# Kernel tuning notes

Measured on AMD Instinct MI355X. Metric: run time of the kernel, lower is better.

## Reference

```python
import numpy as np
import jax
import jax.numpy as jnp
from jax import lax

D_MODEL = 1024
BATCH = 8
SEQ = 2048
DEPTH = 2

CTX_LEN = 256
GRID_W = 64
MIX_DIM = D_MODEL
HEAD_DIM = 64
NA_DIM = MIX_DIM // 2
NA_HEADS = NA_DIM // HEAD_DIM
NA_WIN_ROWS = 8
NA_WIN_COLS = 16
POOL_DIM = MIX_DIM // 4
POOL_WINDOWS = (2, 4, 8, 16)
POOL_GROUPS = len(POOL_WINDOWS)
POOL_GROUP_DIM = POOL_DIM // POOL_GROUPS
ML_DIM = MIX_DIM // 4
ML_HEADS = ML_DIM // HEAD_DIM
ML_CHUNK = 64
ML_CONV_W = 5
ML_N_GATES = 4 * ML_HEADS
IN_COLS = 3 * NA_DIM + POOL_DIM + 4 * ML_DIM + ML_N_GATES
PEER_KEYS = 128
PEER_EXPERTS = PEER_KEYS * PEER_KEYS
PEER_HEADS = 8
PEER_TOPK = 16
PEER_DKEY = 256
PEER_BLOCK = 128
ROPE_BASE = 10000.0
EPS = 1e-6


def _rms(x, g):
    xf = x.astype(jnp.float32)
    y = xf * lax.rsqrt(jnp.mean(xf * xf, axis=-1, keepdims=True) + EPS)
    return (y * g.astype(jnp.float32)).astype(x.dtype)


def _heads(u, n_heads):
    return u.reshape(u.shape[:-1] + (n_heads, HEAD_DIM))


def _split_cols(p):
    sizes = (NA_DIM, NA_DIM, NA_DIM, POOL_DIM, ML_DIM, ML_DIM, ML_DIM, ML_DIM, ML_N_GATES)
    offs = np.cumsum(sizes)[:-1].tolist()
    return jnp.split(p, offs, axis=-1)


def _na_latent(q, k, v, k_ctx, v_ctx, rpb):
    B, S, H, d = q.shape
    R = S // GRID_W
    KR = min(NA_WIN_ROWS, R)
    qg = q.reshape(B, R, GRID_W, H, d)
    kg = k.reshape(B, R, GRID_W, H, d)
    vg = v.reshape(B, R, GRID_W, H, d)
    r = jnp.arange(R)
    r0 = jnp.clip(r - KR // 2, 0, R - KR)
    rows = r0[:, None] + jnp.arange(KR)[None, :]
    k_strip = kg[:, rows]
    v_strip = vg[:, rows]
    cq = jnp.arange(GRID_W)
    c0 = jnp.clip(cq - NA_WIN_COLS // 2, 0, GRID_W - NA_WIN_COLS)
    in_win = (cq[None, :] >= c0[:, None]) & (cq[None, :] < c0[:, None] + NA_WIN_COLS)
    br = rows - r[:, None] + (NA_WIN_ROWS - 1)
    bc = jnp.clip(cq[None, :] - cq[:, None] + (NA_WIN_COLS - 1), 0, 2 * NA_WIN_COLS - 2)
    bias = rpb[:, br[:, None, :, None], bc[None, :, None, :]]
    bias = jnp.transpose(bias, (1, 0, 2, 3, 4)).astype(jnp.float32)
    scale = HEAD_DIM ** -0.5
    s_win = jnp.einsum('brwhd,brkxhd->brhwkx', qg, k_strip).astype(jnp.float32) * scale + bias
    s_win = jnp.where(in_win[:, None, :], s_win, -jnp.inf).reshape(B, R, H, GRID_W, KR * GRID_W)
    s_ctx = jnp.einsum('brwhd,bchd->brhwc', qg, k_ctx).astype(jnp.float32) * scale
    p = jax.nn.softmax(jnp.concatenate([s_win, s_ctx], axis=-1), axis=-1).astype(v.dtype)
    p_win = p[..., :KR * GRID_W].reshape(B, R, H, GRID_W, KR, GRID_W)
    p_ctx = p[..., KR * GRID_W:]
    o = jnp.einsum('brhwkx,brkxhd->brwhd', p_win, v_strip) + jnp.einsum('brhwc,bchd->brwhd', p_ctx, v_ctx)
    return o.reshape(B, S, H * d)


def _na_context(q, k, v):
    s = jnp.einsum('bqhd,bkhd->bhqk', q, k).astype(jnp.float32) * HEAD_DIM ** -0.5
    p = jax.nn.softmax(s, axis=-1).astype(v.dtype)
    o = jnp.einsum('bhqk,bkhd->bqhd', p, v)
    return o.reshape(o.shape[:2] + (NA_DIM,))


def _pool_mix(u, pool_w, pool_scale):
    B, T, _ = u.shape
    ug = u.reshape(B, T, POOL_GROUPS, POOL_GROUP_DIM)
    csum = jnp.concatenate([jnp.zeros((B, 1, POOL_GROUPS, POOL_GROUP_DIM), jnp.float32),
                            jnp.cumsum(ug.astype(jnp.float32), axis=1)], axis=1)
    t = jnp.arange(T)
    outs = []
    for gi, w in enumerate(POOL_WINDOWS):
        lo = jnp.clip(t - w // 2, 0, T - 1)
        hi = jnp.clip(t + (w - w // 2 - 1), 0, T - 1)
        total = csum[:, hi + 1, gi] - csum[:, lo, gi]
        cnt = (hi - lo + 1).astype(jnp.float32)[None, :, None]
        outs.append(total / cnt)
    pooled = jnp.stack(outs, axis=2).astype(u.dtype) - ug
    mixed = jnp.einsum('btgc,gcd->btgd', pooled, pool_w)
    return mixed.reshape(B, T, POOL_DIM) * pool_scale


def _dwconv(u, w):
    C = u.shape[-1]
    return lax.conv_general_dilated(u, w[:, None, :].astype(u.dtype), window_strides=(1,), padding='SAME',
                                    dimension_numbers=('NWC', 'WIO', 'NWC'), feature_group_count=C)


def _axial_rope(T):
    t = jnp.arange(T)
    row = (t // GRID_W).astype(jnp.float32)
    col = (t % GRID_W).astype(jnp.float32)
    nf = HEAD_DIM // 4
    inv = ROPE_BASE ** (-jnp.arange(nf, dtype=jnp.float32) / nf)
    ang = jnp.stack([row[:, None] * inv, col[:, None] * inv], axis=1)
    return jnp.cos(ang), jnp.sin(ang)


def _apply_rope(x, cos, sin):
    xs = x.reshape(x.shape[:-1] + (2, 2, HEAD_DIM // 4))
    a, b = xs[..., 0, :], xs[..., 1, :]
    out = jnp.stack([a * cos - b * sin, a * sin + b * cos], axis=-2)
    return out.reshape(x.shape)


def _mlstm_inputs(uq, uk, uv, ug, conv_w, gate_b, rope):
    qk = jax.nn.silu(_dwconv(jnp.concatenate([uq, uk], axis=-1), conv_w))
    q, k = jnp.split(qk, 2, axis=-1)
    to_h = lambda u: jnp.moveaxis(_heads(u, ML_HEADS).astype(jnp.float32), 2, 1)
    q, k, v = to_h(q), to_h(k), to_h(uv)
    if rope is not None:
        q = _apply_rope(q, *rope)
        k = _apply_rope(k, *rope)
    k = k * HEAD_DIM ** -0.5
    g = ug.astype(jnp.float32) + gate_b.astype(jnp.float32)
    g = jnp.moveaxis(g.reshape(g.shape[:2] + (4, ML_HEADS)), (2, 3), (0, 2))
    gates = (g[0], jax.nn.log_sigmoid(g[1]), g[2], jax.nn.log_sigmoid(g[3]))
    return q, k, v, gates


def _mlstm_chunked(q, k, v, log_i, log_f, state):
    B, H, T, d = q.shape
    L = min(ML_CHUNK, T)
    nc = T // L

    def chunks(a):
        return jnp.moveaxis(a.reshape(a.shape[:2] + (nc, L) + a.shape[3:]), 2, 0)

    lower = jnp.tril(jnp.ones((L, L), dtype=bool))

    def step(carry, inp):
        C, n, m = carry
        qc, kc, vc, ic, fc = inp
        b = jnp.cumsum(fc, axis=-1)
        log_d = jnp.where(lower, b[..., :, None] - b[..., None, :] + ic[..., None, :], -jnp.inf)
        inter = b + m[..., None]
        m_t = jnp.maximum(inter, jnp.max(log_d, axis=-1))
        w_intra = jnp.einsum('bhtd,bhsd->bhts', qc, kc) * jnp.exp(log_d - m_t[..., None])
        w_inter = jnp.exp(inter - m_t)
        num = jnp.einsum('bhts,bhsd->bhtd', w_intra, vc) + w_inter[..., None] * jnp.einsum('bhtd,bhde->bhte', qc, C)
        den = jnp.sum(w_intra, axis=-1) + w_inter * jnp.einsum('bhtd,bhd->bht', qc, n)
        h = num / jnp.maximum(jnp.abs(den), jnp.exp(-m_t))[..., None]
        b_last = b[..., -1]
        log_w = b_last[..., None] - b + ic
        m_new = jnp.maximum(b_last + m, jnp.max(log_w, axis=-1))
        w_s = jnp.exp(log_w - m_new[..., None])
        decay = jnp.exp(b_last + m - m_new)
        C_new = decay[..., None, None] * C + jnp.einsum('bhs,bhsd,bhse->bhde', w_s, kc, vc)
        n_new = decay[..., None] * n + jnp.einsum('bhs,bhsd->bhd', w_s, kc)
        return (C_new, n_new, m_new), h

    state, h = lax.scan(step, state, (chunks(q), chunks(k), chunks(v), chunks(log_i), chunks(log_f)))
    return jnp.moveaxis(h, 0, 2).reshape(B, H, T, d), state


def _mlstm_out(h, uo, norm_g):
    hf = h * lax.rsqrt(jnp.mean(h * h, axis=-1, keepdims=True) + EPS)
    hf = jnp.moveaxis(hf, 1, 2).reshape(h.shape[0], h.shape[2], ML_DIM)
    return (hf * norm_g.astype(jnp.float32)).astype(uo.dtype) * jax.nn.sigmoid(uo)


def _token_mix(xn, hn, w_in, ml_gate_b, na_q_g, na_k_g, na_rpb, pool_w, pool_scale, ml_conv, ml_norm_g,
               need_ctx_out):
    lq, lk, lv, lpool, lmq, lmk, lmv, lmo, lmg = _split_cols(xn @ w_in)
    cq, ck, cv, cpool, cmq, cmk, cmv, cmo, cmg = _split_cols(hn @ w_in)
    qn = lambda u: _rms(_heads(u, NA_HEADS), na_q_g)
    kn = lambda u: _rms(_heads(u, NA_HEADS), na_k_g)
    k_ctx, v_ctx = kn(ck), _heads(cv, NA_HEADS)
    na_lat = _na_latent(qn(lq), kn(lk), _heads(lv, NA_HEADS), k_ctx, v_ctx, na_rpb)
    pool_lat = _pool_mix(lpool, pool_w, pool_scale)
    T = xn.shape[1]
    ql, kl, vl, gl = _mlstm_inputs(lmq, lmk, lmv, lmg, ml_conv, ml_gate_b, _axial_rope(T))
    qc, kc, vc, gc = _mlstm_inputs(cmq, cmk, cmv, cmg, ml_conv, ml_gate_b, None)
    B = xn.shape[0]
    zero = (jnp.zeros((B, ML_HEADS, HEAD_DIM, HEAD_DIM), jnp.float32),
            jnp.zeros((B, ML_HEADS, HEAD_DIM), jnp.float32),
            jnp.zeros((B, ML_HEADS), jnp.float32))
    fl = lambda a: jnp.flip(a, axis=2)
    h_cf, st_f = _mlstm_chunked(qc, kc, vc, gc[0], gc[1], zero)
    h_cb, st_b = _mlstm_chunked(fl(qc), fl(kc), fl(vc), fl(gc[2]), fl(gc[3]), zero)
    h_lf, _ = _mlstm_chunked(ql, kl, vl, gl[0], gl[1], st_f)
    h_lb, _ = _mlstm_chunked(fl(ql), fl(kl), fl(vl), fl(gl[2]), fl(gl[3]), st_b)
    ml_lat = _mlstm_out(h_lf + fl(h_lb), lmo, ml_norm_g)
    y_lat = jnp.concatenate([na_lat, pool_lat, ml_lat], axis=-1)
    if not need_ctx_out:
        return y_lat, None
    na_ctx = _na_context(qn(cq), k_ctx, v_ctx)
    pool_ctx = _pool_mix(cpool, pool_w, pool_scale)
    ml_ctx = _mlstm_out(h_cf + fl(h_cb), cmo, ml_norm_g)
    y_ctx = jnp.concatenate([na_ctx, pool_ctx, ml_ctx], axis=-1)
    return y_lat, y_ctx


def _peer(xn, wq, sub_keys, u_tab, v_tab):
    B, T, D = xn.shape
    n = B * T
    tok = xn.reshape(n, D)
    q = (tok @ wq).reshape(n, PEER_HEADS, 2, PEER_DKEY // 2).astype(jnp.float32)
    s = jnp.einsum('nhpd,hpkd->nhpk', q, sub_keys.astype(jnp.float32))
    s1, i1 = lax.top_k(s[:, :, 0], PEER_TOPK)
    s2, i2 = lax.top_k(s[:, :, 1], PEER_TOPK)
    cand_s = (s1[..., :, None] + s2[..., None, :]).reshape(n, PEER_HEADS, PEER_TOPK * PEER_TOPK)
    cand_i = (i1[..., :, None] * PEER_KEYS + i2[..., None, :]).reshape(n, PEER_HEADS, PEER_TOPK * PEER_TOPK)
    top_s, pos = lax.top_k(cand_s, PEER_TOPK)
    idx = jnp.take_along_axis(cand_i, pos, axis=-1)
    gate = jax.nn.softmax(top_s, axis=-1).astype(xn.dtype)
    nb = n // PEER_BLOCK

    def block(args):
        xb, ib, gb = args
        u_e = u_tab[ib]
        v_e = v_tab[ib]
        a = jax.nn.gelu(jnp.einsum('nd,nhkd->nhk', xb, u_e)) * gb
        return jnp.einsum('nhk,nhkd->nd', a, v_e)

    out = lax.map(block, (tok.reshape(nb, PEER_BLOCK, D),
# ... rest of the reference not shown
```

## Files before the change

kernel.hip:

```cpp
#include <hip/hip_runtime.h>
#include <hip/hip_cooperative_groups.h>
#include <cstdio>
namespace cg = cooperative_groups;

#ifndef MEGA
#define MEGA 1
#endif

typedef unsigned short u16;
typedef __attribute__((ext_vector_type(8))) short bf16x8;
typedef __attribute__((ext_vector_type(4))) float f32x4;

#define ML_ROWS 16384
#define MC_ROWS 2048
#define MT_ROWS 18432
#define INC 2832
#define INC_PAD 2944
#define SLOT 4480
#define SMEM_BYTES 69632
#define NPHASES 27

struct P {
  const float *x, *c, *ctx, *c_ctx, *w_ada, *b_ada, *norm1_g, *w_in, *ml_gate_b, *na_q_g, *na_k_g, *na_rpb,
      *pool_w, *pool_scale, *ml_conv, *ml_norm_g, *w_out, *norm2_g, *peer_wq, *peer_keys, *peer_u, *peer_v;
  float* out;
  u16 *WinT, *WoutT, *WsT, *Ub, *Vb;
  float* mod;
  u16* xn;
  u16* U;
  float* MQK;
  u16* Y;
  float* S;
  float* G;
  float* mst;
// ... 12 lines not shown
};

__device__ __forceinline__ u16 f2bf(float f) {
  unsigned u = __float_as_uint(f);
  u += 0x7fffu + ((u >> 16) & 1u);
  return (u16)(u >> 16);
}
__device__ __forceinline__ float bf2f(u16 h) { return __uint_as_float(((unsigned)h) << 16); }
__device__ __forceinline__ float bflo(unsigned u) { return __uint_as_float(u << 16); }
__device__ __forceinline__ float bfhi(unsigned u) { return __uint_as_float(u & 0xffff0000u); }
__device__ __forceinline__ unsigned pack2(float a, float b) { return (unsigned)f2bf(a) | ((unsigned)f2bf(b) << 16); }
__device__ __forceinline__ unsigned q8pack(float a, float b, float c, float d) {
  int qa = __float2int_rn(a), qb = __float2int_rn(b), qc = __float2int_rn(c), qd = __float2int_rn(d);
  return (unsigned)(qa & 0xff) | ((unsigned)(qb & 0xff) << 8) | ((unsigned)(qc & 0xff) << 16) | ((unsigned)(qd & 0xff) << 24);
}
__device__ __forceinline__ float wave_sum(float v) {
#pragma unroll
  for (int o = 32; o; o >>= 1) v += __shfl_xor(v, o);
  return v;
}
__device__ __forceinline__ void wave_argmax(float& v, int& i) {
#pragma unroll
  for (int o = 32; o; o >>= 1) {
    float ov = __shfl_xor(v, o);
    int oi = __shfl_xor(i, o);
    if (ov > v || (ov == v && oi < i)) { v = ov; i = oi; }
  }
}
__device__ __forceinline__ float sigmoidf_(float x) { return 1.f / (1.f + __expf(-x)); }
__device__ __forceinline__ float siluf_(float x) { return x / (1.f + __expf(-x)); }
// ... 49 lines not shown
            if (og + 1u == (tg + 1u) * nx) xb_add(&bar[XB_TOPGEN], 1u);
            else XB_SPIN(xb_ld(&bar[XB_TOPGEN]) == tg, bar);
            __builtin_amdgcn_fence(__ATOMIC_ACQUIRE, "agent");
            xb_add(&bar[XB_XGEN(b.x)], 1u);
            asm volatile("s_waitcnt vmcnt(0)" ::: "memory");
        } else {
            XB_SPIN(xb_ld(&bar[XB_XGEN(b.x)]) == gen, bar);
            __builtin_amdgcn_fence(__ATOMIC_ACQUIRE, "agent");
            asm volatile("s_waitcnt vmcnt(0)" ::: "memory");
        }
    }
    __syncthreads();
}

__device__ __forceinline__ void transpose_item(const float* __restrict__ src, int N, u16* __restrict__ dst, int kt, int nt, float* tl) {
  const int tid = threadIdx.x;
#pragma unroll 4
  for (int i = 0; i < 16; i++) {
    int idx = tid + 256 * i;
    int kk = idx >> 6, nn = idx & 63;
    int n = nt * 64 + nn;
    float v = (n < N) ? src[(size_t)(kt * 64 + kk) * N + n] : 0.f;
    tl[kk * 65 + nn] = v;
  }
  __syncthreads();
#pragma unroll 4
  for (int i = 0; i < 16; i++) {
    int idx = tid + 256 * i;
    int nn = idx >> 6, kk = idx & 63;
    dst[(size_t)(nt * 64 + nn) * 1024 + kt * 64 + kk] = f2bf(tl[kk * 65 + nn]);
  }
  __syncthreads();
}

__device__ __forceinline__ void wst_item(const P& p, int it, float* sm) {
  const int tid = threadIdx.x;
  int l = it >> 8, hp = (it >> 4) & 15, dt = it & 15;
  float* As = sm;
  float* Ks = sm + 64 * 33;
  const float* wq = p.peer_wq + (size_t)l * 1024 * 2048;
  const float* keys = p.peer_keys + ((size_t)l * 16 + hp) * 128 * 128;
  int d = tid & 63, cg_ = tid >> 6;
  float acc[32];
#pragma unroll
  for (int c = 0; c < 32; c++) acc[c] = 0.f;
  for (int jc = 0; jc < 4; jc++) {
    __syncthreads();
#pragma unroll
    for (int i = 0; i < 8; i++) {
      int idx = tid + 256 * i;
      int dd = idx >> 5, j = idx & 31;
      As[dd * 33 + j] = wq[(size_t)(dt * 64 + dd) * 2048 + hp * 128 + jc * 32 + j];
    }
#pragma unroll
    for (int i = 0; i < 16; i++) {
      int idx = tid + 256 * i;
      int k = idx >> 5, j = idx & 31;
      Ks[k * 33 + j] = keys[k * 128 + jc * 32 + j];
    }
    __syncthreads();
    for (int j = 0; j < 32; j++) {
      float a = As[d * 33 + j];
#pragma unroll
      for (int c = 0; c < 32; c++) acc[c] += a * Ks[(cg_ * 32 + c) * 33 + j];
    }
  }
  u16* dst = p.WsT + (size_t)l * 2048 * 1024;
#pragma unroll
  for (int c = 0; c < 32; c++) dst[(size_t)(hp * 128 + cg_ * 32 + c) * 1024 + dt * 64 + d] = f2bf(acc[c]);
  __syncthreads();
}

__device__ __forceinline__ void mod_item(const P& p, int it, float* sm) {
  const int tid = threadIdx.x;
  int l = it / 96, cc = it % 96;
  float* sc = sm;
  float* red = sm + 9216;
  for (int idx = tid; idx < 9216; idx += 256) {
    int r = idx >> 10, k = idx & 1023;
    float v = (r < 8) ? p.c[r * 1024 + k] : p.c_ctx[k];
    sc[idx] = siluf_(v);
  }
  __syncthreads();
  int cl = tid & 63, kg = tid >> 6;
  int col = cc * 64 + cl;
  float acc[9];
#pragma unroll
  for (int r = 0; r < 9; r++) acc[r] = 0.f;
  const float* wa = p.w_ada + (size_t)l * 1024 * 6144;
// ... 7 lines not shown
  for (int r = 0; r < 9; r++) red[(kg * 9 + r) * 64 + cl] = acc[r];
  __syncthreads();
  if (kg == 0) {
    float bb = p.b_ada[l * 6144 + col];
#pragma unroll
    for (int r = 0; r < 9; r++) {
      float s = red[(0 * 9 + r) * 64 + cl] + red[(1 * 9 + r) * 64 + cl] + red[(2 * 9 + r) * 64 + cl] + red[(3 * 9 + r) * 64 + cl];
      p.mod[(size_t)(l * 9 + r) * 6144 + col] = s + bb;
    }
  }
  __syncthreads();
}

__device__ __forceinline__ void phase_prologue(const P& p, char* smem) {
  float* sm = (float*)smem;
  const int tid = threadIdx.x;
  const int N_A = 2 * 16 * 46, N_B = 2 * 16 * 16, N_C = 512, N_D = 192, N_E = 4096;
  const int total = N_A + N_B + N_C + N_D + N_E;
  for (int item = blockIdx.x; item < total; item += gridDim.x) {
    int it = item;
    if (it < N_D) { mod_item(p, it, sm); continue; }
    it -= N_D;
    if (it < N_C) { wst_item(p, it, sm); continue; }
    it -= N_C;
    if (it < N_A) {
      int l = it / (16 * 46), r = it % (16 * 46);
      transpose_item(p.w_in + (size_t)l * 1024 * INC, INC, p.WinT + (size_t)l * INC_PAD * 1024, r / 46, r % 46, sm);
      continue;
    }
    it -= N_A;
    if (it < N_B) {
      int l = it >> 8, r = it & 255;
// ... 50 lines not shown
        w_ = __builtin_amdgcn_cvt_pk_fp8_f32(v3.x * scl, v3.y * scl, 0, false);
        w_ = __builtin_amdgcn_cvt_pk_fp8_f32(v3.z * scl, v3.w * scl, w_, true);
        o.w = (unsigned)w_;
        {
          unsigned G = (unsigned)chunk * 1024u + (unsigned)q;
          unsigned ll = G >> 20, ee = (G >> 6) & 16383u, cgp = G & 63u;
          size_t off = ((size_t)((ll * 8u + (cgp >> 3)) * 16384u + ee)) * 128 + (cgp & 7u) * 16;
          *(uint4*)(dstb + off) = o;
        }
      }
    }
  }
}

__device__ __forceinline__ void phase_norm(const P& p, int l, int which) {
  const int tid = threadIdx.x, lane = tid & 63, w = tid >> 6;
  const int nrows = (which == 2 && l == 1) ? ML_ROWS : MT_ROWS;
  const float* g = (which == 1 ? p.norm1_g : p.norm2_g) + l * 1024;
  for (int item = blockIdx.x; item * 4 < nrows; item += gridDim.x) {
    int row = item * 4 + w;
    const float* src;
    if (l == 0 && which == 1) src = row < ML_ROWS ? p.x + (size_t)row * 1024 : p.ctx + (size_t)(row - ML_ROWS) * 1024;
    else src = row < ML_ROWS ? p.out + (size_t)row * 1024 : p.hc + (size_t)(row - ML_ROWS) * 1024;
    int mr = row < ML_ROWS ? (row >> 11) : 8;
    const float* modp = p.mod + (size_t)(l * 9 + mr) * 6144;
    const float* sh = modp + (which == 1 ? 0 : 3072);
    const float* sc = modp + (which == 1 ? 1024 : 4096);
    float4 v[4];
    float ss = 0.f;
#pragma unroll
    for (int i = 0; i < 4; i++) {
// ... 26 lines not shown
      for (int o = 32; o; o >>= 1) omax = fmaxf(omax, __shfl_xor(omax, o));
      const float inv = omax > 0.f ? 127.f / omax : 0.f;
#pragma unroll
      for (int i = 0; i < 4; i++)
        ((unsigned*)(p.xq + (size_t)row * 1024))[i * 64 + lane] = q8pack(ov[i * 4] * inv, ov[i * 4 + 1] * inv, ov[i * 4 + 2] * inv, ov[i * 4 + 3] * inv);
      if (lane == 0) p.sx[row] = omax * (1.f / 127.f);
    }
  }
}

template <int EPI>
__device__ __forceinline__ void phase_gemm(const P& p, int l, const u16* __restrict__ A, const u16* __restrict__ Bt, int mtiles, int ntiles,
                           char* smem) {
  u16* As = (u16*)smem;
  u16* Bs = As + 128 * 72;
  const int tid = threadIdx.x, lane = tid & 63, w = tid >> 6, wm = w >> 1, wn = w & 1;
  const int lr = lane & 15, quad = lane >> 4;
  const int xk = blockIdx.x & 7, lb = blockIdx.x >> 3, nb = gridDim.x >> 3;
  const int mg = xk >> 1;
  const int nh0 = (ntiles + 1) >> 1;
  const int nbase = (xk & 1) ? nh0 : 0, nloc = (xk & 1) ? (ntiles - nh0) : nh0;
  const int mcount = (mtiles - mg + 3) >> 2;
  const int nlocal = mcount * nloc;
  for (int li = lb; li < nlocal; li += nb) {
    int mi = li / nloc;
    int mt = mg + 4 * mi, nt = nbase + (li - mi * nloc);
    int m0 = mt * 128, n0 = nt * 128;
    f32x4 acc[4][4];
#pragma unroll
    for (int i = 0; i < 4; i++)
#pragma unroll
// ... 53 lines not shown
          const float4 g1 = *(const float4*)(p.mod + (size_t)(l * 9 + mr) * 6144 + 2048 + col);
          float4 sv;
          if (l == 0) sv = row < ML_ROWS ? *(const float4*)(p.x + (size_t)row * 1024 + col) : *(const float4*)(p.ctx + (size_t)(row - ML_ROWS) * 1024 + col);
          else sv = *(const float4*)(p.out + (size_t)row * 1024 + col);
          float* dst = row < ML_ROWS ? p.out + (size_t)row * 1024 + col : p.hc + (size_t)(row - ML_ROWS) * 1024 + col;
          *(float4*)dst = make_float4(sv.x + g1.x * v[0], sv.y + g1.y * v[1], sv.z + g1.z * v[2], sv.w + g1.w * v[3]);
        } else {
          *(float4*)(p.S + (size_t)row * 2048 + col) = make_float4(v[0], v[1], v[2], v[3]);
        }
      }
  }
}

__device__ __forceinline__ void vt_item(const P& p, int it, u16* tl);
__device__ __forceinline__ void phase_mixprep(const P& p, int l, char* smem) {
  const int tid = threadIdx.x;
  float* pl = (float*)smem;
  const int N_QK = MT_ROWS * 16 / 256;
  const int N_POOL = (l == 0 ? MT_ROWS : ML_ROWS) / 16;
  const int N_PREP = MT_ROWS / 8;
  const int N_VT = 2304 + 1152;
  const int total = N_QK + N_POOL + N_PREP + N_VT;
  for (int item = blockIdx.x; item < total; item += gridDim.x) {
    int it = item;
    if (it >= N_QK + N_POOL + N_PREP) { vt_item(p, it - (N_QK + N_POOL + N_PREP), (u16*)smem); continue; }
    if (it < N_QK) {
      int gi = it * 256 + tid;
      int row = gi >> 4, sub = gi & 15;
      int qk = sub >> 3, h = sub & 7;
      u16* ptr = p.U + (size_t)row * INC + qk * 512 + h * 64;
      const float* g = (qk ? p.na_k_g : p.na_q_g) + l * 64;
      uint4 v[8];
      float ss = 0.f;
#pragma unroll
      for (int c = 0; c < 8; c++) {
        v[c] = ((const uint4*)ptr)[c];
        float a;
        a = bflo(v[c].x); ss += a * a; a = bfhi(v[c].x); ss += a * a;
// ... 51 lines not shown
      for (int tt = 0; tt < 16; tt++) acc[tt] = 0.f;
      int d = ch & 63;
      const float* pw = p.pool_w + ((size_t)(l * 4 + g) * 64) * 64 + d;
      for (int c = 0; c < 64; c++) {
        float wv = pw[c * 64];
#pragma unroll
        for (int tt = 0; tt < 16; tt++) acc[tt] += pl[tt * 256 + g * 64 + c] * wv;
      }
      float ps = p.pool_scale[l * 256 + ch];
#pragma unroll
      for (int tt = 0; tt < 16; tt++) p.Y[(size_t)(row0 + tt) * 1024 + 512 + ch] = f2bf(acc[tt] * ps);
      continue;
    }
    it -= N_POOL;
    {
      const int row0 = it * 8;
      int base, T;
      if (row0 < ML_ROWS) { base = (row0 >> 11) << 11; T = 2048; }
      else { base = ML_ROWS + (((row0 - ML_ROWS) >> 8) << 8); T = 256; }
      const int t0 = row0 - base;
      const int qk = tid >> 7, hh = (tid >> 5) & 3, ax = (tid >> 4) & 1, f = tid & 15;
      const int ca = qk * 256 + hh * 64 + ax * 32 + f, cb = ca + 16;
      float ua[12], ub[12];
#pragma unroll
      for (int j = 0; j < 12; j++) {
        int tt = t0 + j - 2;
        bool ok = (tt >= 0) && (tt < T);
        const u16* ur = p.U + (size_t)(base + (ok ? tt : t0)) * INC + 1792;
        ua[j] = ok ? bf2f(ur[ca]) : 0.f;
        ub[j] = ok ? bf2f(ur[cb]) : 0.f;
      }
      float wa[5], wb[5];
#pragma unroll
      for (int j = 0; j < 5; j++) { wa[j] = p.ml_conv[(l * 5 + j) * 512 + ca]; wb[j] = p.ml_conv[(l * 5 + j) * 512 + cb]; }
      const float inv = __expf(-(float)f * (9.210340371976184f / 16.f));
#pragma unroll
      for (int i = 0; i < 8; i++) {
        float a = 0.f, b = 0.f;
#pragma unroll
        for (int j = 0; j < 5; j++) { a += wa[j] * ua[i + j]; b += wb[j] * ub[i + j]; }
        a = siluf_(a);
        b = siluf_(b);
        if (row0 < ML_ROWS) {
          int t = t0 + i;
          float pos = (float)(ax == 0 ? (t >> 6) : (t & 63));
          float ang = pos * inv;
          float cs = __cosf(ang), sn = __sinf(ang);
          float oa = a * cs - b * sn, ob = a * sn + b * cs;
          a = oa; b = ob;
        }
        if (qk) { a *= 0.125f; b *= 0.125f; }
        ((u16*)p.MQK)[(size_t)(row0 + i) * 512 + ca] = f2bf(a);
        ((u16*)p.MQK)[(size_t)(row0 + i) * 512 + cb] = f2bf(b);
      }
      if (tid < 128) {
        int gi = tid & 15;
        float gv = p.G[row0 * 16 + tid] + p.ml_gate_b[l * 16 + gi];
        if ((gi >> 2) & 1) gv = fminf(gv, 0.f) - log1pf(__expf(-fabsf(gv)));
        p.G[row0 * 16 + tid] = gv;
      }
    }
  }
}

#define VT_CTX_OFF ((size_t)8 * 8 * 64 * 2048)
#define VTM_CTX_OFF ((size_t)8 * 4 * 64 * 2048)
__device__ __forceinline__ void vt_item(const P& p, int it, u16* tl) {
  const int tid = threadIdx.x;
  int b, h, tt, row0, TK, col0;
  u16* dst;
  if (it < 2048) { b = it >> 8; h = (it >> 5) & 7; tt = it & 31; row0 = b * 2048 + tt * 64; TK = 2048; col0 = 1024 + h * 64; dst = p.VT + (size_t)((b * 8 + h) * 64) * 2048 + tt * 64; }
  else if (it < 2304) { int ci = it - 2048; b = ci >> 5; h = (ci >> 2) & 7; tt = ci & 3; row0 = ML_ROWS + b * 256 + tt * 64; TK = 256; col0 = 1024 + h * 64; dst = p.VT + VT_CTX_OFF + (size_t)((b * 8 + h) * 64) * 256 + tt * 64; }
  else if (it < 2304 + 1024) { int mi = it - 2304; b = mi >> 7; h = (mi >> 5) & 3; tt = mi & 31; row0 = b * 2048 + tt * 64; TK = 2048; col0 = 2304 + h * 64; dst = p.VTm + (size_t)((b * 4 + h) * 64) * 2048 + tt * 64; }
  else { int mi = it - 3328; b = mi >> 4; h = (mi >> 2) & 3; tt = mi & 3; row0 = ML_ROWS + b * 256 + tt * 64; TK = 256; col0 = 2304 + h * 64; dst = p.VTm + VTM_CTX_OFF + (size_t)((b * 4 + h) * 64) * 256 + tt * 64; }
  __syncthreads();
  {
    int i = tid >> 2, part = tid & 3;
    const uint4* src = (const uint4*)(p.U + (size_t)(row0 + i) * INC + col0 + part * 16);
    uint4 v0 = src[0], v1 = src[1];
    unsigned* t32 = (unsigned*)(tl + i * 66 + part * 16);
    t32[0] = v0.x; t32[1] = v0.y; t32[2] = v0.z; t32[3] = v0.w;
    t32[4] = v1.x; t32[5] = v1.y; t32[6] = v1.z; t32[7] = v1.w;
  }
// ... 1 lines not shown
  {
    int d = tid >> 2, part = tid & 3;
    unsigned o[8];
#pragma unroll
    for (int k = 0; k < 8; k++) {
      unsigned lo = tl[(part * 16 + 2 * k) * 66 + d], hi = tl[(part * 16 + 2 * k + 1) * 66 + d];
      o[k] = lo | (hi << 16);
    }
    uint4* dp = (uint4*)(dst + (size_t)d * TK + part * 16);
    dp[0] = make_uint4(o[0], o[1], o[2], o[3]);
    dp[1] = make_uint4(o[4], o[5], o[6], o[7]);
  }
}

__device__ __forceinline__ void attn_item(const P& p, int l, int item, float* sb) {
  const int tid = threadIdx.x, lane = tid & 63, w = tid >> 6, q = lane & 15, quad = lane >> 4;
  const bool latent = item < 2048;
  int b, r = 0, h, qb = 0;
  if (latent) { b = item >> 8; r = (item >> 3) & 31; h = item & 7; }
  else { int ci = item - 2048; b = ci >> 5; qb = (ci >> 3) & 3; h = ci & 7; }
  const int r0 = min(max(r - 4, 0), 24);
  __syncthreads();
  if (latent) {
    int kr = tid >> 5, j = tid & 31;
    if (j < 31) sb[tid] = p.na_rpb[(size_t)((l * 8 + h) * 15 + (r0 + kr - r + 7)) * 31 + j];
  }
  __syncthreads();
  const int qc = w * 16 + q;
  const int qrow = latent ? (b * 2048 + r * 64 + qc) : (ML_ROWS + b * 256 + qb * 64 + qc);
  const int cs = (w == 0) ? 0 : (w == 1) ? 8 : (w == 2) ? 24 : 32;
  const int c0 = min(max(qc - 8, 0), 48);
// ... 93 lines not shown
}

__device__ __forceinline__ int ml_row(int b, int dir, int j, int pp) {
  if (j < 4) {
    int pos = j * 64 + pp;
    int t = dir ? 255 - pos : pos;
    return ML_ROWS + b * 256 + t;
  } else {
    int pos = (j - 4) * 64 + pp;
    int t = dir ? 2047 - pos : pos;
    return b * 2048 + t;
  }
}

__device__ __forceinline__ void mlstmA_item(const P& p, int it, float* sm) {
  const int tid = threadIdx.x, lane = tid & 63;
  int seq = it / 36, j = it % 36;
  int b = seq >> 3, h = (seq >> 1) & 3, dir = seq & 1;
  float* ks = sm;
  float* vs = sm + 64 * 65;
  float* wsm = sm + 2 * 64 * 65;
  float* slot = p.mst + (size_t)it * SLOT;
  const u16* mqk = (const u16*)p.MQK;
  __syncthreads();
  for (int idx = tid; idx < 4096; idx += 256) {
    int pp = idx >> 6, d = idx & 63;
    int row = ml_row(b, dir, j, pp);
    ks[pp * 65 + d] = bf2f(mqk[(size_t)row * 512 + 256 + h * 64 + d]);
    vs[pp * 65 + d] = bf2f(p.U[(size_t)row * INC + 2304 + h * 64 + d]);
  }
  if (tid < 64) {
// ... 46 lines not shown
    else attn_item(p, l, item - N_MLA, (float*)smem);
  }
}
__device__ __forceinline__ void mlB_item(const P& p, int item);
__device__ __forceinline__ void phase_attn_mlB(const P& p, int l, char* smem) {
  const int N_ATT = (l == 0 ? 2304 : 2048) - ATT_SPLIT;
  const int N_MLB = 64 * 17;
  const int total = N_ATT + N_MLB;
  for (int item = blockIdx.x; item < total; item += gridDim.x) {
    if (item < N_MLB) mlB_item(p, item);
    else attn_item(p, l, ATT_SPLIT + item - N_MLB, (float*)smem);
  }
}

__device__ __forceinline__ void mlB_item(const P& p, int item) {
  const int tid = threadIdx.x;
  int seq = item / 17, ech = item - seq * 17;
  int el = ech * 256 + tid;
  if (el >= 4160) return;
  float* base = p.mst + (size_t)(seq * 36) * SLOT;
  float loc[36], bl[36], ml[36];
#pragma unroll
  for (int j = 0; j < 36; j++) {
    loc[j] = base[(size_t)j * SLOT + el];
    bl[j] = base[(size_t)j * SLOT + 4160];
    ml[j] = base[(size_t)j * SLOT + 4161];
  }
  float m = 0.f, val = 0.f;
#pragma unroll
  for (int j = 0; j < 36; j++) {
    base[(size_t)j * SLOT + el] = val;
    if (el == 0) base[(size_t)j * SLOT + 4162] = m;
    float mn = fmaxf(bl[j] + m, ml[j]);
    val = __expf(bl[j] + m - mn) * val + __expf(ml[j] - mn) * loc[j];
    m = mn;
  }
}

__device__ __forceinline__ bf16x8 pack8(float4 a, float4 b) {
  union { bf16x8 v; unsigned u[4]; } r;
  r.u[0] = pack2(a.x, a.y); r.u[1] = pack2(a.z, a.w); r.u[2] = pack2(b.x, b.y); r.u[3] = pack2(b.z, b.w);
  return r.v;
}
__device__ __forceinline__ void phase_mlC(const P& p, int l, char* smem) {
  const int tid = threadIdx.x, lane = tid & 63, w = tid >> 6, q = lane & 15, quad = lane >> 4;
  const u16* mqk = (const u16*)p.MQK;
  const int nch = (l == 0) ? 36 : 32;
  const int total = 32 * nch;
  const int mrow = (q >> 2) * 8 + (q & 3);
  for (int item = blockIdx.x; item < total; item += gridDim.x) {
    int bh = item / nch, c = item % nch + (l == 0 ? 0 : 4);
    int b = bh >> 2, h = bh & 3;
    const int rowbase = (c < 4) ? (ML_ROWS + b * 256 + c * 64) : (b * 2048 + (c - 4) * 64);
    const int tau_t = w * 16 + q;
    const int trow = rowbase + tau_t;
    const bf16x8 bq0 = *(const bf16x8*)(mqk + (size_t)trow * 512 + h * 64 + quad * 8);
    const bf16x8 bq1 = *(const bf16x8*)(mqk + (size_t)trow * 512 + h * 64 + 32 + quad * 8);
    const u16* vt = (c < 4) ? (p.VTm + VTM_CTX_OFF + (size_t)((b * 4 + h) * 64 + q) * 256 + c * 64 + quad * 8)
                            : (p.VTm + (size_t)((b * 4 + h) * 64 + q) * 2048 + (c - 4) * 64 + quad * 8);
    const size_t vstr = (c < 4) ? (size_t)16 * 256 : (size_t)16 * 2048;
// ... 1 lines not shown
#pragma unroll
    for (int et = 0; et < 4; et++) hs[et] = (f32x4){0.f, 0.f, 0.f, 0.f};
#pragma unroll 1
    for (int dir = 0; dir < 2; dir++) {
      int j = dir ? (c < 4 ? 3 - c : 4 + 31 - (c - 4)) : c;
      const float* slot = p.mst + (size_t)(((b * 4 + h) * 2 + dir) * 36 + j) * SLOT;
      const int pt = dir ? 63 - tau_t : tau_t;
      const float m0 = slot[4162];
      const float bt = slot[4224 + pt];
      const float mt = bt + fmaxf(m0, slot[4352 + pt]);
      const float winter = __expf(bt + m0 - mt);
      f32x4 aw[4], ac[4];
#pragma unroll
      for (int et = 0; et < 4; et++) { aw[et] = (f32x4){0.f, 0.f, 0.f, 0.f}; ac[et] = (f32x4){0.f, 0.f, 0.f, 0.f}; }
      float dsum = 0.f;
#pragma unroll
      for (int kb = 0; kb < 2; kb++) {
        float wv[8];
#pragma unroll
        for (int T = 0; T < 2; T++) {
          const u16* kp = mqk + (size_t)(rowbase + kb * 32 + mrow + T * 4) * 512 + 256 + h * 64 + quad * 8;
          bf16x8 a0 = *(const bf16x8*)kp;
          bf16x8 a1 = *(const bf16x8*)(kp + 32);
          f32x4 sacc = (f32x4){0.f, 0.f, 0.f, 0.f};
          sacc = __builtin_amdgcn_mfma_f32_16x16x32_bf16(a0, bq0, sacc, 0, 0, 0);
          sacc = __builtin_amdgcn_mfma_f32_16x16x32_bf16(a1, bq1, sacc, 0, 0, 0);
#pragma unroll
          for (int rr = 0; rr < 4; rr++) {
            int tau_s = kb * 32 + quad * 8 + T * 4 + rr;
            int ps = dir ? 63 - tau_s : tau_s;
            bool valid = dir ? (tau_s >= tau_t) : (tau_s <= tau_t);
            float cs = slot[4288 + ps];
            float v = valid ? sacc[rr] * __expf(bt - mt + cs) : 0.f;
            wv[T * 4 + rr] = v;
            dsum += v;
          }
        }
        union { bf16x8 v; unsigned u[4]; } pk;
        pk.u[0] = pack2(wv[0], wv[1]); pk.u[1] = pack2(wv[2], wv[3]); pk.u[2] = pack2(wv[4], wv[5]); pk.u[3] = pack2(wv[6], wv[7]);
#pragma unroll
        for (int et = 0; et < 4; et++) {
          bf16x8 av = *(const bf16x8*)(vt + et * vstr + kb * 32);
          aw[et] = __builtin_amdgcn_mfma_f32_16x16x32_bf16(av, pk.v, aw[et], 0, 0, 0);
        }
      }
#pragma unroll
      for (int et = 0; et < 4; et++) {
        const float* cp = slot + (et * 16 + q) * 64 + quad * 8;
        bf16x8 c0 = pack8(*(const float4*)cp, *(const float4*)(cp + 4));
        bf16x8 c1 = pack8(*(const float4*)(cp + 32), *(const float4*)(cp + 36));
        ac[et] = __builtin_amdgcn_mfma_f32_16x16x32_bf16(c0, bq0, ac[et], 0, 0, 0);
        ac[et] = __builtin_amdgcn_mfma_f32_16x16x32_bf16(c1, bq1, ac[et], 0, 0, 0);
      }
      float qn = 0.f;
      {
        const float* np_ = slot + 4096 + quad * 8;
        float4 n0 = *(const float4*)np_, n1 = *(const float4*)(np_ + 4), n2 = *(const float4*)(np_ + 32), n3 = *(const float4*)(np_ + 36);
        union { bf16x8 v; unsigned u[4]; } q0, q1;
        q0.v = bq0; q1.v = bq1;
        qn += bflo(q0.u[0]) * n0.x + bfhi(q0.u[0]) * n0.y + bflo(q0.u[1]) * n0.z + bfhi(q0.u[1]) * n0.w;
        qn += bflo(q0.u[2]) * n1.x + bfhi(q0.u[2]) * n1.y + bflo(q0.u[3]) * n1.z + bfhi(q0.u[3]) * n1.w;
// ... 94 lines not shown
    _Pragma("unroll 1") for (; bit >= 0; --bit) {                                          \
      const unsigned c = pf | (1u << bit);                                                 \
      int n = COUNT;                                                                       \
      n = __builtin_amdgcn_readfirstlane(n);                                               \
      if (n >= 16) { pf = c; if (n == 16) break; }                                         \
    }                                                                                      \
  }                                                                                        \
  return (unsigned)__builtin_amdgcn_readfirstlane((int)pf);
__device__ __forceinline__ unsigned radix_thr2(unsigned k0, unsigned k1) {
  RADIX_BODY((__popcll(__ballot(k0 >= c)) + __popcll(__ballot(k1 >= c))))
}
__device__ __forceinline__ unsigned radix_thr4(unsigned k0, unsigned k1, unsigned k2, unsigned k3) {
  RADIX_BODY((__popcll(__ballot(k0 >= c)) + __popcll(__ballot(k1 >= c)) + __popcll(__ballot(k2 >= c)) + __popcll(__ballot(k3 >= c))))
}
__device__ __forceinline__ void phase_peer_topk(const P& p, int l, char* smem) {
  const int tid = threadIdx.x, lane = tid & 63, w = tid >> 6;
  float* wl = (float*)smem + w * 512;
  float* cs = wl;
  int* ci = (int*)(wl + 32);
  int* el = (int*)(wl + 64);
  float* sl = wl + 192;
  const int nrows = (l == 1) ? ML_ROWS : MT_ROWS;
  const int nw = gridDim.x * 4;
  for (int row = blockIdx.x * 4 + w; row < nrows; row += nw) {
    float na0, na1, nb0, nb1;
    {
      const float* sp0 = p.S + (size_t)row * 2048;
      na0 = sp0[lane]; na1 = sp0[64 + lane]; nb0 = sp0[128 + lane]; nb1 = sp0[192 + lane];
    }
#pragma unroll 1
    for (int h = 0; h < 8; h++) {
// ... 136 lines not shown
    if (valid) {
      hq[(B + 0) * 8 + es] = k2[0];
      hq[(B + 1) * 8 + es] = k2[1];
    }
  } else {
    const int col = k * 128 + (lane & 7) * 16 + B;
    float2* dst = (float2*)(t < ML_ROWS ? p.out + (size_t)t * 1024 + col : p.hc + (size_t)(t - ML_ROWS) * 1024 + col);
    float2 cur = rmw;
    cur.x += gsc.x * 0.125f * k2[0];
    cur.y += gsc.y * 0.125f * k2[1];
    if (valid) *dst = cur;
  }
}
template <int PH>
__device__ __forceinline__ void phase_peer_uv(const P& p, int l, char* smem) {
  const int tid = threadIdx.x, lane = tid & 63, w = tid >> 6;
  int* idA = (int*)smem + w * 512;
  int* idB = idA + 128;
  float* alA = (float*)(idA + 256);
  float* alB = alA + 128;
  const int nrows = (l == 1) ? ML_ROWS : MT_ROWS;
  const int k = blockIdx.x & 7;
  const int gw = (blockIdx.x >> 3) * 4 + w, ngw = (gridDim.x >> 3) * 4;
  const unsigned char* tab = (const unsigned char*)(PH == 0 ? p.Ub : p.Vb) + (size_t)((l * 8 + k) * 16384) * 128 + (lane & 7) * 16;
  PeerMeta M;
  uint4 rrA[16], rrB[16];
  uint4 xqA = make_uint4(0, 0, 0, 0), xqB = xqA;
  float2 rmA = make_float2(0.f, 0.f), rmB = rmA, gsA = rmA, gsB = rmA;
  if (gw >= nrows) return;
  const int nit = (nrows - gw + ngw - 1) / ngw;
  const int tlast = gw + (nit - 1) * ngw;
// ... 1 lines not shown
  peer_issue<PH>(M, idA, alA, tab, lane, rrA, xqA, rmA, gsA);
  peer_load_meta<PH>(p, l, min(gw + ngw, tlast), k, lane, M);
#pragma unroll 1
  for (int i = 0; i < nit; i += 2) {
    const int tA = gw + i * ngw, tB = tA + ngw;
    peer_issue<PH>(M, idB, alB, tab, lane, rrB, xqB, rmB, gsB);
    peer_load_meta<PH>(p, l, min(tB + ngw, tlast), k, lane, M);
    peer_compute<PH>(p, l, tA, true, k, lane, rrA, xqA, alA, rmA, gsA);
    peer_issue<PH>(M, idA, alA, tab, lane, rrA, xqA, rmA, gsA);
    peer_load_meta<PH>(p, l, min(tB + 2 * ngw, tlast), k, lane, M);
    peer_compute<PH>(p, l, min(tB, tlast), tB <= tlast, k, lane, rrB, xqB, alB, rmB, gsB);
  }
}

__device__ __forceinline__ void phase_peer_act(const P& p, int l) {
  const int tid = threadIdx.x, lane = tid & 63, w = tid >> 6;
  const int nrows = (l == 1) ? ML_ROWS : MT_ROWS;
  const int nw = gridDim.x * 4;
  for (int t = blockIdx.x * 4 + w; t < nrows; t += nw) {
    float h0 = 0.f, h1 = 0.f;
#pragma unroll
    for (int kk = 0; kk < 8; kk++) {
      h0 += p.hp[((size_t)t * 8 + kk) * 128 + lane];
      h1 += p.hp[((size_t)t * 8 + kk) * 128 + 64 + lane];
    }
    const float sxt = p.sx[t];
    const float s0 = p.slist[(size_t)t * 128 + lane] * sxt, s1 = p.slist[(size_t)t * 128 + 64 + lane] * sxt;
    const float g0 = p.glist[(size_t)t * 128 + lane], g1 = p.glist[(size_t)t * 128 + 64 + lane];
    p.glist[(size_t)t * 128 + lane] = gelu_tanh(h0 * s0) * g0;
    p.glist[(size_t)t * 128 + 64 + lane] = gelu_tanh(h1 * s1) * g1;
  }
// ... 7 lines not shown
#define LAYER(l, base)                                                                                                    \
  RUN(base + 0, phase_norm(p, l, 1))                                                                                     \
  RUN(base + 1, phase_gemm<0>(p, l, p.xn, p.WinT + (size_t)l * INC_PAD * 1024, MT_ROWS / 128, INC_PAD / 128, smem))     \
  RUN(base + 2, phase_mixprep(p, l, smem))                                                                               \
  RUN(base + 3, phase_attn_mlA(p, l, smem))                                                                              \
  RUN(base + 4, phase_attn_mlB(p, l, smem))                                                                                            \
  RUN(base + 5, phase_mlC(p, l, smem))                                                                                   \
  RUN(base + 6, phase_gemm<1>(p, l, p.Y, p.WoutT + (size_t)l * 1024 * 1024, (l == 0 ? MT_ROWS : ML_ROWS) / 128, 8, smem)) \
  RUN(base + 7, phase_norm(p, l, 2))                                                                                     \
  RUN(base + 8, phase_gemm<2>(p, l, p.xn, p.WsT + (size_t)l * 2048 * 1024, (l == 0 ? MT_ROWS : ML_ROWS) / 128, 16, smem)) \
  RUN(base + 9, phase_peer_topk(p, l, smem))                                                                             \
  RUN(base + 10, phase_peer_uv<0>(p, l, smem))                                                                            \
  RUN(base + 11, phase_peer_act(p, l))                                                                                   \
  RUN(base + 12, phase_peer_uv<1>(p, l, smem))

__global__ void __launch_bounds__(256, 2) fwd_kernel(P p) {
  __shared__ __attribute__((aligned(16))) char smem[SMEM_BYTES];
  __shared__ uint4 xb_words;
  cg::grid_group grid = cg::this_grid();
  const int lo = (int)p.ph_lo, hi = (int)p.ph_hi;
  if (threadIdx.x == 0) xb_words = make_uint4(0u, 0u, 0u, 0u);
  __syncthreads();
  XcdBarrier xb = xcd_barrier_post(p.bar, (volatile LAS unsigned*)&xb_words);
  if (hi - lo > 1) grid.sync();
  RUN(0, phase_prologue(p, smem))
  LAYER(0, 1)
  LAYER(1, 14)
}

extern "C" void kernel_launch(void* const* d_in, const int* in_sizes, int n_in, void* d_out, int out_size, void* d_ws,
                              size_t ws_size, hipStream_t stream) {
  static int grid_blocks = 0;
  if (!grid_blocks) {
    int dev = 0, cus = 0, per_cu = 0;
    hipGetDevice(&dev);
    hipDeviceGetAttribute(&cus, hipDeviceAttributeMultiprocessorCount, dev);
    hipOccupancyMaxActiveBlocksPerMultiprocessor(&per_cu, fwd_kernel, 256, 0);
    if (per_cu < 1) per_cu = 1;
    if (per_cu > 2) per_cu = 2;
    grid_blocks = (cus * per_cu) & ~7;
  }
  P p{};
  const float** ins = (const float**)&p;
  for (int i = 0; i < 22; i++) ins[i] = (const float*)d_in[i];
  p.out = (float*)d_out;
  char* ws = (char*)d_ws;
  size_t off = 0;
  auto take = [&](size_t bytes) { char* r = ws + off; off += (bytes + 255) & ~(size_t)255; return r; };
  p.WinT = (u16*)take((size_t)2 * INC_PAD * 1024 * 2);
  p.WoutT = (u16*)take((size_t)2 * 1024 * 1024 * 2);
  p.WsT = (u16*)take((size_t)2 * 2048 * 1024 * 2);
  p.Ub = (u16*)take((size_t)2 * 16384 * 1024);
  p.Vb = (u16*)take((size_t)2 * 16384 * 1024);
  p.xq = (signed char*)take((size_t)MT_ROWS * 1024);
// ... 35 lines not shown
```

Measured before the change: 3.160 ms.

## Raise persistent kernel occupancy to three blocks per CU and shrink LDS

Cuts shared memory to 48 KB and raises launch bounds and the grid cap from 2 to 3 blocks per CU, so the persistent megakernel runs more resident blocks. To fit register and LDS limits it hides threadIdx from the optimizer, halves the conv-prep rows per item and limits unrolling in mlC. It also rewrites the PEER key-folding prologue item to use fp32 MFMA directly from global memory with no LDS staging. The risks are register spills or reduced per-block efficiency under the tighter register budget, and any phase still using more than 48 KB of shared memory would now overflow.

```diff
diff --git a/kernel.hip b/kernel.hip
--- a/kernel.hip
+++ b/kernel.hip
@@ -17,7 +17,7 @@
 #define INC 2832
 #define INC_PAD 2944
 #define SLOT 4480
-#define SMEM_BYTES 69632
+#define SMEM_BYTES 49152
 #define NPHASES 27
 
 struct P {
@@ -60,6 +60,7 @@
   int qa = __float2int_rn(a), qb = __float2int_rn(b), qc = __float2int_rn(c), qd = __float2int_rn(d);
   return (unsigned)(qa & 0xff) | ((unsigned)(qb & 0xff) << 8) | ((unsigned)(qc & 0xff) << 16) | ((unsigned)(qd & 0xff) << 24);
 }
+__device__ __forceinline__ int opaque_tid() { int t = threadIdx.x; asm volatile("" : "+v"(t)); return t; }
 __device__ __forceinline__ float wave_sum(float v) {
 #pragma unroll
   for (int o = 32; o; o >>= 1) v += __shfl_xor(v, o);
@@ -139,7 +140,7 @@
 }
 
 __device__ __forceinline__ void transpose_item(const float* __restrict__ src, int N, u16* __restrict__ dst, int kt, int nt, float* tl) {
-  const int tid = threadIdx.x;
+  const int tid = opaque_tid();
 #pragma unroll 4
   for (int i = 0; i < 16; i++) {
     int idx = tid + 256 * i;
@@ -159,45 +160,39 @@
 }
 
 __device__ __forceinline__ void wst_item(const P& p, int it, float* sm) {
-  const int tid = threadIdx.x;
-  int l = it >> 8, hp = (it >> 4) & 15, dt = it & 15;
-  float* As = sm;
-  float* Ks = sm + 64 * 33;
-  const float* wq = p.peer_wq + (size_t)l * 1024 * 2048;
-  const float* keys = p.peer_keys + ((size_t)l * 16 + hp) * 128 * 128;
-  int d = tid & 63, cg_ = tid >> 6;
-  float acc[32];
-#pragma unroll
-  for (int c = 0; c < 32; c++) acc[c] = 0.f;
-  for (int jc = 0; jc < 4; jc++) {
-    __syncthreads();
-#pragma unroll
-    for (int i = 0; i < 8; i++) {
-      int idx = tid + 256 * i;
-      int dd = idx >> 5, j = idx & 31;
-      As[dd * 33 + j] = wq[(size_t)(dt * 64 + dd) * 2048 + hp * 128 + jc * 32 + j];
-    }
-#pragma unroll
-    for (int i = 0; i < 16; i++) {
-      int idx = tid + 256 * i;
-      int k = idx >> 5, j = idx & 31;
-      Ks[k * 33 + j] = keys[k * 128 + jc * 32 + j];
-    }
-    __syncthreads();
-    for (int j = 0; j < 32; j++) {
-      float a = As[d * 33 + j];
-#pragma unroll
-      for (int c = 0; c < 32; c++) acc[c] += a * Ks[(cg_ * 32 + c) * 33 + j];
-    }
-  }
-  u16* dst = p.WsT + (size_t)l * 2048 * 1024;
-#pragma unroll
-  for (int c = 0; c < 32; c++) dst[(size_t)(hp * 128 + cg_ * 32 + c) * 1024 + dt * 64 + d] = f2bf(acc[c]);
-  __syncthreads();
+  (void)sm;
+  const int tid = opaque_tid(), lane = tid & 63, w = tid >> 6, r = lane & 15, quad = lane >> 4;
+  const int l = it >> 9, rem = it & 511, hp = rem >> 5, kt = (rem >> 2) & 7, dchunk = rem & 3;
+  const float* wq = p.peer_wq + (size_t)l * 1024 * 2048 + hp * 128 + quad * 4;
+  const float* keys = p.peer_keys + ((size_t)(l * 16 + hp) * 128 + kt * 16 + r) * 128 + quad * 4;
+  const int dbase = dchunk * 256 + w * 64;
+  f32x4 acc[4];
+#pragma unroll
+  for (int dt = 0; dt < 4; dt++) acc[dt] = (f32x4){0.f, 0.f, 0.f, 0.f};
+#pragma unroll 2
+  for (int jj = 0; jj < 8; jj++) {
+    const float4 b4 = *(const float4*)(keys + jj * 16);
+#pragma unroll
+    for (int dt = 0; dt < 4; dt++) {
+      const float4 a4 = *(const float4*)(wq + (size_t)(dbase + dt * 16 + r) * 2048 + jj * 16);
+      acc[dt] = __builtin_amdgcn_mfma_f32_16x16x4f32(a4.x, b4.x, acc[dt], 0, 0, 0);
+      acc[dt] = __builtin_amdgcn_mfma_f32_16x16x4f32(a4.y, b4.y, acc[dt], 0, 0, 0);
+      acc[dt] = __builtin_amdgcn_mfma_f32_16x16x4f32(a4.z, b4.z, acc[dt], 0, 0, 0);
+      acc[dt] = __builtin_amdgcn_mfma_f32_16x16x4f32(a4.w, b4.w, acc[dt], 0, 0, 0);
+    }
+  }
+  u16* dst = p.WsT + (size_t)l * 2048 * 1024 + (size_t)(hp * 128 + kt * 16 + r) * 1024 + dbase + quad * 4;
+#pragma unroll
+  for (int dt = 0; dt < 4; dt++) {
+    uint2 o;
+    o.x = pack2(acc[dt][0], acc[dt][1]);
+    o.y = pack2(acc[dt][2], acc[dt][3]);
+    *(uint2*)(dst + dt * 16) = o;
+  }
 }
 
 __device__ __forceinline__ void mod_item(const P& p, int it, float* sm) {
-  const int tid = threadIdx.x;
+  const int tid = opaque_tid();
   int l = it / 96, cc = it % 96;
   float* sc = sm;
   float* red = sm + 9216;
@@ -235,8 +230,8 @@
 
 __device__ __forceinline__ void phase_prologue(const P& p, char* smem) {
   float* sm = (float*)smem;
-  const int tid = threadIdx.x;
-  const int N_A = 2 * 16 * 46, N_B = 2 * 16 * 16, N_C = 512, N_D = 192, N_E = 4096;
+  const int tid = opaque_tid();
+  const int N_A = 2 * 16 * 46, N_B = 2 * 16 * 16, N_C = 1024, N_D = 192, N_E = 4096;
   const int total = N_A + N_B + N_C + N_D + N_E;
   for (int item = blockIdx.x; item < total; item += gridDim.x) {
     int it = item;
@@ -317,7 +312,7 @@
 }
 
 __device__ __forceinline__ void phase_norm(const P& p, int l, int which) {
-  const int tid = threadIdx.x, lane = tid & 63, w = tid >> 6;
+  const int tid = opaque_tid(), lane = tid & 63, w = tid >> 6;
   const int nrows = (which == 2 && l == 1) ? ML_ROWS : MT_ROWS;
   const float* g = (which == 1 ? p.norm1_g : p.norm2_g) + l * 1024;
   for (int item = blockIdx.x; item * 4 < nrows; item += gridDim.x) {
@@ -374,7 +369,7 @@
                            char* smem) {
   u16* As = (u16*)smem;
   u16* Bs = As + 128 * 72;
-  const int tid = threadIdx.x, lane = tid & 63, w = tid >> 6, wm = w >> 1, wn = w & 1;
+  const int tid = opaque_tid(), lane = tid & 63, w = tid >> 6, wm = w >> 1, wn = w & 1;
   const int lr = lane & 15, quad = lane >> 4;
   const int xk = blockIdx.x & 7, lb = blockIdx.x >> 3, nb = gridDim.x >> 3;
   const int mg = xk >> 1;
@@ -458,14 +453,14 @@
 
 __device__ __forceinline__ void vt_item(const P& p, int it, u16* tl);
 __device__ __forceinline__ void phase_mixprep(const P& p, int l, char* smem) {
-  const int tid = threadIdx.x;
   float* pl = (float*)smem;
   const int N_QK = MT_ROWS * 16 / 256;
   const int N_POOL = (l == 0 ? MT_ROWS : ML_ROWS) / 16;
-  const int N_PREP = MT_ROWS / 8;
+  const int N_PREP = MT_ROWS / 4;
   const int N_VT = 2304 + 1152;
   const int total = N_QK + N_POOL + N_PREP + N_VT;
   for (int item = blockIdx.x; item < total; item += gridDim.x) {
+    const int tid = opaque_tid();
     int it = item;
     if (it >= N_QK + N_POOL + N_PREP) { vt_item(p, it - (N_QK + N_POOL + N_PREP), (u16*)smem); continue; }
     if (it < N_QK) {
@@ -547,16 +542,16 @@
     }
     it -= N_POOL;
     {
-      const int row0 = it * 8;
+      const int row0 = it * 4;
       int base, T;
       if (row0 < ML_ROWS) { base = (row0 >> 11) << 11; T = 2048; }
       else { base = ML_ROWS + (((row0 - ML_ROWS) >> 8) << 8); T = 256; }
       const int t0 = row0 - base;
       const int qk = tid >> 7, hh = (tid >> 5) & 3, ax = (tid >> 4) & 1, f = tid & 15;
       const int ca = qk * 256 + hh * 64 + ax * 32 + f, cb = ca + 16;
-      float ua[12], ub[12];
-#pragma unroll
-      for (int j = 0; j < 12; j++) {
+      float ua[8], ub[8];
+#pragma unroll
+      for (int j = 0; j < 8; j++) {
         int tt = t0 + j - 2;
         bool ok = (tt >= 0) && (tt < T);
         const u16* ur = p.U + (size_t)(base + (ok ? tt : t0)) * INC + 1792;
@@ -568,7 +563,7 @@
       for (int j = 0; j < 5; j++) { wa[j] = p.ml_conv[(l * 5 + j) * 512 + ca]; wb[j] = p.ml_conv[(l * 5 + j) * 512 + cb]; }
       const float inv = __expf(-(float)f * (9.210340371976184f / 16.f));
 #pragma unroll
-      for (int i = 0; i < 8; i++) {
+      for (int i = 0; i < 4; i++) {
         float a = 0.f, b = 0.f;
 #pragma unroll
         for (int j = 0; j < 5; j++) { a += wa[j] * ua[i + j]; b += wb[j] * ub[i + j]; }
@@ -586,7 +581,7 @@
         ((u16*)p.MQK)[(size_t)(row0 + i) * 512 + ca] = f2bf(a);
         ((u16*)p.MQK)[(size_t)(row0 + i) * 512 + cb] = f2bf(b);
       }
-      if (tid < 128) {
+      if (tid < 64) {
         int gi = tid & 15;
         float gv = p.G[row0 * 16 + tid] + p.ml_gate_b[l * 16 + gi];
         if ((gi >> 2) & 1) gv = fminf(gv, 0.f) - log1pf(__expf(-fabsf(gv)));
@@ -599,7 +594,7 @@
 #define VT_CTX_OFF ((size_t)8 * 8 * 64 * 2048)
 #define VTM_CTX_OFF ((size_t)8 * 4 * 64 * 2048)
 __device__ __forceinline__ void vt_item(const P& p, int it, u16* tl) {
-  const int tid = threadIdx.x;
+  const int tid = opaque_tid();
   int b, h, tt, row0, TK, col0;
   u16* dst;
   if (it < 2048) { b = it >> 8; h = (it >> 5) & 7; tt = it & 31; row0 = b * 2048 + tt * 64; TK = 2048; col0 = 1024 + h * 64; dst = p.VT + (size_t)((b * 8 + h) * 64) * 2048 + tt * 64; }
@@ -631,7 +626,7 @@
 }
 
 __device__ __forceinline__ void attn_item(const P& p, int l, int item, float* sb) {
-  const int tid = threadIdx.x, lane = tid & 63, w = tid >> 6, q = lane & 15, quad = lane >> 4;
+  const int tid = opaque_tid(), lane = tid & 63, w = tid >> 6, q = lane & 15, quad = lane >> 4;
   const bool latent = item < 2048;
   int b, r = 0, h, qb = 0;
   if (latent) { b = item >> 8; r = (item >> 3) & 31; h = item & 7; }
@@ -755,7 +750,7 @@
 }
 
 __device__ __forceinline__ void mlstmA_item(const P& p, int it, float* sm) {
-  const int tid = threadIdx.x, lane = tid & 63;
+  const int tid = opaque_tid(), lane = tid & 63;
   int seq = it / 36, j = it % 36;
   int b = seq >> 3, h = (seq >> 1) & 3, dir = seq & 1;
   float* ks = sm;
@@ -832,7 +827,7 @@
 }
 
 __device__ __forceinline__ void mlB_item(const P& p, int item) {
-  const int tid = threadIdx.x;
+  const int tid = opaque_tid();
   int seq = item / 17, ech = item - seq * 17;
   int el = ech * 256 + tid;
   if (el >= 4160) return;
@@ -861,7 +856,7 @@
   return r.v;
 }
 __device__ __forceinline__ void phase_mlC(const P& p, int l, char* smem) {
-  const int tid = threadIdx.x, lane = tid & 63, w = tid >> 6, q = lane & 15, quad = lane >> 4;
+  const int tid = opaque_tid(), lane = tid & 63, w = tid >> 6, q = lane & 15, quad = lane >> 4;
   const u16* mqk = (const u16*)p.MQK;
   const int nch = (l == 0) ? 36 : 32;
   const int total = 32 * nch;
@@ -893,7 +888,7 @@
 #pragma unroll
       for (int et = 0; et < 4; et++) { aw[et] = (f32x4){0.f, 0.f, 0.f, 0.f}; ac[et] = (f32x4){0.f, 0.f, 0.f, 0.f}; }
       float dsum = 0.f;
-#pragma unroll
+#pragma unroll 1
       for (int kb = 0; kb < 2; kb++) {
         float wv[8];
 #pragma unroll
@@ -923,7 +918,7 @@
           aw[et] = __builtin_amdgcn_mfma_f32_16x16x32_bf16(av, pk.v, aw[et], 0, 0, 0);
         }
       }
-#pragma unroll
+#pragma unroll 2
       for (int et = 0; et < 4; et++) {
         const float* cp = slot + (et * 16 + q) * 64 + quad * 8;
         bf16x8 c0 = pack8(*(const float4*)cp, *(const float4*)(cp + 4));
@@ -1048,7 +1043,7 @@
   RADIX_BODY((__popcll(__ballot(k0 >= c)) + __popcll(__ballot(k1 >= c)) + __popcll(__ballot(k2 >= c)) + __popcll(__ballot(k3 >= c))))
 }
 __device__ __forceinline__ void phase_peer_topk(const P& p, int l, char* smem) {
-  const int tid = threadIdx.x, lane = tid & 63, w = tid >> 6;
+  const int tid = opaque_tid(), lane = tid & 63, w = tid >> 6;
   float* wl = (float*)smem + w * 512;
   float* cs = wl;
   int* ci = (int*)(wl + 32);
@@ -1215,7 +1210,7 @@
 }
 template <int PH>
 __device__ __forceinline__ void phase_peer_uv(const P& p, int l, char* smem) {
-  const int tid = threadIdx.x, lane = tid & 63, w = tid >> 6;
+  const int tid = opaque_tid(), lane = tid & 63, w = tid >> 6;
   int* idA = (int*)smem + w * 512;
   int* idB = idA + 128;
   float* alA = (float*)(idA + 256);
@@ -1247,7 +1242,7 @@
 }
 
 __device__ __forceinline__ void phase_peer_act(const P& p, int l) {
-  const int tid = threadIdx.x, lane = tid & 63, w = tid >> 6;
+  const int tid = opaque_tid(), lane = tid & 63, w = tid >> 6;
   const int nrows = (l == 1) ? ML_ROWS : MT_ROWS;
   const int nw = gridDim.x * 4;
   for (int t = blockIdx.x * 4 + w; t < nrows; t += nw) {
@@ -1285,7 +1280,7 @@
   RUN(base + 11, phase_peer_act(p, l))                                                                                   \
   RUN(base + 12, phase_peer_uv<1>(p, l, smem))
 
-__global__ void __launch_bounds__(256, 2) fwd_kernel(P p) {
+__global__ void __launch_bounds__(256, 3) fwd_kernel(P p) {
   __shared__ __attribute__((aligned(16))) char smem[SMEM_BYTES];
   __shared__ uint4 xb_words;
   cg::grid_group grid = cg::this_grid();
@@ -1308,7 +1303,7 @@
     hipDeviceGetAttribute(&cus, hipDeviceAttributeMultiprocessorCount, dev);
     hipOccupancyMaxActiveBlocksPerMultiprocessor(&per_cu, fwd_kernel, 256, 0);
     if (per_cu < 1) per_cu = 1;
-    if (per_cu > 2) per_cu = 2;
+    if (per_cu > 3) per_cu = 3;
     grid_blocks = (cus * per_cu) & ~7;
   }
   P p{};
```

Result: faster. 2.894 ms (-8.4%).
